# Kernel optimization log

Measured on AMD Instinct MI355X. Metric: run time of the kernel, lower is better.

Reference implementation:

```python
import math
import jax
import jax.numpy as jnp
from jax import lax
import numpy as np

D_MODEL = 1024
BATCH = 4
SEQ = 8192
DEPTH = 2

GRID_W = 64
HEAD_DIM = 64
N_BRANCH = 4
BRANCH_W = 256
Q_BLOCK = 128
ROPE_THETA = 10000.0
EPS = 1e-6
NEG_INF = -1e30

MLA_HEADS = 4
MLA_Q_LORA = 256
MLA_KV_LORA = 128
MLA_NOPE = 64
MLA_ROPE = 32
MLA_V = 64

GQA_HEADS = 4
GQA_KV_HEADS = 2

DIL_PATTERNS = ((128, 1), (512, 4), (2048, 16))
DIL_GROUPS = 3
DIL_HEADS = 4

WIN_HEADS = 4
WIN_KV_HEADS = 2
WIN_HALF = 128
WIN_BLOCK = 128

T5_BUCKETS = 32
T5_MAX_DIST = 1024
T5_HEADS = DIL_GROUPS * DIL_HEADS + WIN_HEADS

IN_WIDTHS = (
    MLA_Q_LORA, MLA_KV_LORA, MLA_ROPE,
    GQA_HEADS * HEAD_DIM, GQA_KV_HEADS * HEAD_DIM, GQA_KV_HEADS * HEAD_DIM,
    DIL_GROUPS * DIL_HEADS * HEAD_DIM, DIL_GROUPS * DIL_HEADS * HEAD_DIM, DIL_GROUPS * DIL_HEADS * HEAD_DIM,
    WIN_HEADS * HEAD_DIM, WIN_KV_HEADS * HEAD_DIM, WIN_KV_HEADS * HEAD_DIM,
    N_BRANCH * BRANCH_W,
    N_BRANCH * D_MODEL,
)
IN_WIDTH = sum(IN_WIDTHS)


def rms_norm(x, g):
    xf = x.astype(jnp.float32)
    y = xf * lax.rsqrt(jnp.mean(xf * xf, axis=-1, keepdims=True) + EPS)
    return (y * g.astype(jnp.float32)).astype(x.dtype)


def rope_angles(pos, dim):
    inv = ROPE_THETA ** (-jnp.arange(0, dim, 2, dtype=jnp.float32) / dim)
    return pos.astype(jnp.float32)[:, None] * inv[None, :]


def apply_rope(x, ang):
    half = x.shape[-1] // 2
    xf = x.astype(jnp.float32)
    cos = jnp.cos(ang)[None, :, None, :]
    sin = jnp.sin(ang)[None, :, None, :]
    x1, x2 = xf[..., :half], xf[..., half:]
    return jnp.concatenate([x1 * cos - x2 * sin, x1 * sin + x2 * cos], axis=-1).astype(x.dtype)


def axial_rope(x, ang_row, ang_col):
    half = x.shape[-1] // 2
    return jnp.concatenate([apply_rope(x[..., :half], ang_row), apply_rope(x[..., half:], ang_col)], axis=-1)


def t5_bucket(rel):
    nb = T5_BUCKETS // 2
    max_exact = nb // 2
    n = jnp.abs(rel)
    nf = jnp.maximum(n, 1).astype(jnp.float32)
    large = max_exact + (jnp.log(nf / max_exact) / math.log(T5_MAX_DIST / max_exact)
                         * (nb - max_exact)).astype(jnp.int32)
    large = jnp.minimum(large, nb - 1)
    return jnp.where(rel > 0, nb, 0) + jnp.where(n < max_exact, n, large)


def band_t5_bias(table, block, stride, head_lo, hk, g):
    offs = jnp.arange(3 * block)[None, :] - block - jnp.arange(block)[:, None]
    bias = table[t5_bucket(offs * stride)][..., head_lo:head_lo + hk * g]
    return jnp.transpose(bias, (2, 0, 1)).reshape(hk, g, block, 3 * block).astype(jnp.float32)


def dense_attention(q, k, v):
    b, s, hk, g, d = q.shape
    scale = d ** -0.5
    nblk = s // Q_BLOCK
    qb = jnp.moveaxis(q.reshape(b, nblk, Q_BLOCK, hk, g, d), 1, 0)

    def attend(q_blk):
        logits = jnp.einsum("bqkgd,bskd->bkgqs", q_blk, k).astype(jnp.float32) * scale
        p = jax.nn.softmax(logits, axis=-1).astype(v.dtype)
        return jnp.einsum("bkgqs,bskd->bqkgd", p, v)

    out = lax.map(attend, qb)
    return jnp.moveaxis(out, 0, 1).reshape(b, s, hk, g, v.shape[-1])


def banded_attention(q, k, v, half_window, block, bias, sink):
    b, L, hk, g, d = q.shape
    dv = v.shape[-1]
    scale = d ** -0.5
    nblk = -(-L // block)
    lp = nblk * block
    pad = lp - L
    qp = jnp.pad(q, ((0, 0), (0, pad), (0, 0), (0, 0), (0, 0)))
    kp = jnp.pad(k, ((0, 0), (block, block + pad), (0, 0), (0, 0)))
    vp = jnp.pad(v, ((0, 0), (block, block + pad), (0, 0), (0, 0)))
    valid = jnp.pad(jnp.ones((L,), dtype=bool), (block, block + pad)).reshape(nblk + 2, block)
    kb = kp.reshape(b, nblk + 2, block, hk, d)
    vb = vp.reshape(b, nblk + 2, block, hk, dv)
    kband = jnp.concatenate([kb[:, :-2], kb[:, 1:-1], kb[:, 2:]], axis=2)
    vband = jnp.concatenate([vb[:, :-2], vb[:, 1:-1], vb[:, 2:]], axis=2)
    kvalid = jnp.concatenate([valid[:-2], valid[1:-1], valid[2:]], axis=1)
    offs = jnp.arange(3 * block)[None, :] - block - jnp.arange(block)[:, None]
    mask = (jnp.abs(offs) <= half_window)[None, :, :] & kvalid[:, None, :]
    qb = qp.reshape(b, nblk, block, hk, g, d)
    logits = jnp.einsum("bnqkgd,bnskd->bnkgqs", qb, kband).astype(jnp.float32) * scale + bias
    logits = jnp.where(mask[None, :, None, None], logits, NEG_INF)
    m = jnp.max(logits, axis=-1, keepdims=True)
    if sink is not None:
        sk = sink.astype(jnp.float32)[None, None, :, :, None, None]
        m = jnp.maximum(m, sk)
        e = jnp.exp(logits - m)
        ssum = jnp.sum(e, axis=-1, keepdims=True) + jnp.exp(sk - m)
    else:
        e = jnp.exp(logits - m)
        ssum = jnp.sum(e, axis=-1, keepdims=True)
    p = (e / ssum).astype(v.dtype)
    out = jnp.einsum("bnkgqs,bnskd->bnqkgd", p, vband).reshape(b, lp, hk, g, dv)[:, :L]
    lse = (m + jnp.log(ssum))[..., 0]
    lse = jnp.transpose(lse, (0, 1, 4, 2, 3)).reshape(b, lp, hk, g)[:, :L]
    return out, lse


def dilated_group(q, k, v, dilation, half_steps, bias):
    b, s, h, d = q.shape
    L = s // dilation

    def to_sub(t):
        return t.reshape(b, L, dilation, h, d).transpose(0, 2, 1, 3, 4).reshape(b * dilation, L, h, d)

    out, lse = banded_attention(to_sub(q)[:, :, :, None, :], to_sub(k), to_sub(v),
                                half_steps, half_steps, bias, None)
    out = out[:, :, :, 0].reshape(b, dilation, L, h, d).transpose(0, 2, 1, 3, 4).reshape(b, s, h, d)
    lse = lse[..., 0].reshape(b, dilation, L, h).transpose(0, 2, 1, 3).reshape(b, s, h)
    return out, lse


def setup_inputs(seed: int = 0) -> dict:
    key = jax.random.key(seed)
    ks = jax.random.split(key, 16)
    f32 = jnp.float32

    def nrm(k, shape, scale):
        return jax.random.normal(k, shape, f32) * scale

    def gain(k, shape):
        return 1.0 + 0.05 * jax.random.normal(k, shape, f32)

    return {
        "x": nrm(ks[0], (BATCH, SEQ, D_MODEL), 1.0),
        "norm_g": gain(ks[1], (DEPTH, D_MODEL)),
        "w_in": nrm(ks[2], (DEPTH, D_MODEL, IN_WIDTH), D_MODEL ** -0.5),
        "mla_q_norm_g": gain(ks[3], (DEPTH, MLA_Q_LORA)),
        "mla_kv_norm_g": gain(ks[4], (DEPTH, MLA_KV_LORA)),
        "w_mla_q_up": nrm(ks[5], (DEPTH, MLA_Q_LORA, MLA_HEADS * (MLA_NOPE + MLA_ROPE)), MLA_Q_LORA ** -0.5),
        "w_mla_kv_up": nrm(ks[6], (DEPTH, MLA_KV_LORA, MLA_HEADS * (MLA_NOPE + MLA_V)), MLA_KV_LORA ** -0.5),
        "gqa_q_norm_g": gain(ks[7], (DEPTH, HEAD_DIM)),
        "gqa_k_norm_g": gain(ks[8], (DEPTH, HEAD_DIM)),
        "win_sink": nrm(ks[9], (DEPTH, WIN_HEADS), 0.5),
        "t5_table": nrm(ks[10], (T5_BUCKETS, T5_HEADS), 0.2),
        "w_branch": nrm(ks[11], (DEPTH, N_BRANCH, BRANCH_W, D_MODEL), BRANCH_W ** -0.5),
        "w_out": nrm(ks[12], (DEPTH, D_MODEL, D_MODEL), D_MODEL ** -0.5),
        "final_norm_g": gain(ks[13], (D_MODEL,)),
    }


def reference(x, norm_g, w_in, mla_q_norm_g, mla_kv_norm_g, w_mla_q_up, w_mla_kv_up,
              gqa_q_norm_g, gqa_k_norm_g, win_sink, t5_table, w_branch, w_out, final_norm_g):
    b, s, _ = x.shape
    rows = s // GRID_W
    pos = jnp.arange(s, dtype=jnp.int32)
    row_idx = jnp.repeat(jnp.arange(rows, dtype=jnp.int32), GRID_W)
    col_idx = jnp.tile(jnp.arange(GRID_W, dtype=jnp.int32), rows)
    ang_1d = rope_angles(pos, MLA_ROPE)
    ang_row = rope_angles(row_idx, HEAD_DIM // 2)
    ang_col = rope_angles(col_idx, HEAD_DIM // 2)

    dil_bias = [band_t5_bias(t5_table, w // (2 * r), r, gi * DIL_HEADS, DIL_HEADS, 1)
                for gi, (w, r) in enumerate(DIL_PATTERNS)]
    g_win = WIN_HEADS // WIN_KV_HEADS
    win_bias = band_t5_bias(t5_table, WIN_BLOCK, 1, DIL_GROUPS * DIL_HEADS, WIN_KV_HEADS, g_win)
    split_at = np.cumsum(IN_WIDTHS)[:-1].tolist()
    g_gqa = GQA_HEADS // GQA_KV_HEADS

    for l in range(DEPTH):
        xn = rms_norm(x, norm_g[l])
        proj = xn @ w_in[l]
        (a_q, a_kv, a_kr, b_q, b_k, b_v, c_q, c_k, c_v,
         d_q, d_k, d_v, gate_path, merge_logits) = jnp.split(proj, split_at, axis=-1)

        cq = rms_norm(a_q, mla_q_norm_g[l])
        qa = (cq @ w_mla_q_up[l]).reshape(b, s, MLA_HEADS, MLA_NOPE + MLA_ROPE)
        q_a = jnp.concatenate([qa[..., :MLA_NOPE], apply_rope(qa[..., MLA_NOPE:], ang_1d)], axis=-1)
        ckv = rms_norm(a_kv, mla_kv_norm_g[l])
        kv = (ckv @ w_mla_kv_up[l]).reshape(b, s, MLA_HEADS, MLA_NOPE + MLA_V)
        k_rope = apply_rope(a_kr[:, :, None, :], ang_1d)
        k_a = jnp.concatenate([kv[..., :MLA_NOPE],
                               jnp.broadcast_to(k_rope, (b, s, MLA_HEADS, MLA_ROPE))], axis=-1)
        y_a = dense_attention(q_a[:, :, :, None, :], k_a, kv[..., MLA_NOPE:]).reshape(b, s, MLA_HEADS * MLA_V)

        q_b = axial_rope(rms_norm(b_q.reshape(b, s, GQA_HEADS, HEAD_DIM), gqa_q_norm_g[l]), ang_row, ang_col)
        k_b = axial_rope(rms_norm(b_k.reshape(b, s, GQA_KV_HEADS, HEAD_DIM), gqa_k_norm_g[l]), ang_row, ang_col)
        y_b = dense_attention(q_b.reshape(b, s, GQA_KV_HEADS, g_gqa, HEAD_DIM), k_b,
                              b_v.reshape(b, s, GQA_KV_HEADS, HEAD_DIM)).reshape(b, s, GQA_HEADS * HEAD_DIM)

        cq5 = c_q.reshape(b, s, DIL_GROUPS, DIL_HEADS, HEAD_DIM)
        ck5 = c_k.reshape(b, s, DIL_GROUPS, DIL_HEADS, HEAD_DIM)
        cv5 = c_v.reshape(b, s, DIL_GROUPS, DIL_HEADS, HEAD_DIM)
        outs, lses = [], []
        for gi, (w, r) in enumerate(DIL_PATTERNS):
            o, lse = dilated_group(cq5[:, :, gi], ck5[:, :, gi], cv5[:, :, gi], r, w // (2 * r), dil_bias[gi])
            outs.append(o)
            lses.append(lse)
        alpha = jax.nn.softmax(jnp.stack(lses, axis=0), axis=0)
        y_c = jnp.sum(alpha[..., None] * jnp.stack(outs, axis=0).astype(jnp.float32), axis=0)
        y_c = y_c.astype(x.dtype).reshape(b, s, DIL_HEADS * HEAD_DIM)

        y_d, _ = banded_attention(d_q.reshape(b, s, WIN_KV_HEADS, g_win, HEAD_DIM),
                                  d_k.reshape(b, s, WIN_KV_HEADS, HEAD_DIM),
                                  d_v.reshape(b, s, WIN_KV_HEADS, HEAD_DIM),
                                  WIN_HALF, WIN_BLOCK, win_bias,
                                  win_sink[l].reshape(WIN_KV_HEADS, g_win))
        y_d = y_d.reshape(b, s, WIN_HEADS * HEAD_DIM)

        y = jnp.concatenate([y_a, y_b, y_c, y_d], axis=-1) * jax.nn.silu(gate_path)
        branch = jnp.einsum("bsnc,ncd->bsnd", y.reshape(b, s, N_BRANCH, BRANCH_W), w_branch[l])
        gates = jax.nn.sigmoid(merge_logits.reshape(b, s, N_BRANCH, D_MODEL))
        x = x + jnp.sum(gates * branch, axis=2) @ w_out[l]

    return rms_norm(x, final_norm_g)
```

## Files before the change

### kernel.hip

```cpp
#include <hip/hip_runtime.h>
#include <hip/hip_cooperative_groups.h>
#include <cstdio>
namespace cg = cooperative_groups;

typedef unsigned short bf16_t;
using bf16x8 = __attribute__((ext_vector_type(8))) short;
using f32x4 = __attribute__((ext_vector_type(4))) float;
using u32x4 = __attribute__((ext_vector_type(4))) unsigned;
using f32x16 = __attribute__((ext_vector_type(16))) float;
using bf16x4 = __attribute__((ext_vector_type(4))) short;
#define DI __device__ __forceinline__

constexpr int SEQ = 8192;
constexpr int PW = 4864;
constexpr int C_BQ = 0, C_BK = 256, C_BV = 384, C_CQ = 512, C_CK = 1280, C_CV = 2048, C_DQ = 2816, C_DK = 3072,
              C_DV = 3200, C_GATE = 3328, C_AQ = 4352, C_AKV = 4608, C_AKR = 4736;
constexpr int C_MERGED = 512;

struct Params {
  const float* x; const float* norm_g; const float* w_in; const float* q_norm_g; const float* kv_norm_g;
  const float* w_q_up; const float* w_kv_up; const float* gq_g; const float* gk_g; const float* sink;
  const float* t5; const float* w_branch; const float* w_out; const float* final_g;
  float* out; char* ws;
};
// ... 87 lines not shown
}

DI void prep_item(const Params& p, int item, float* tile) {
  if (item < 5584) {
    int l = item / 2792, r = item % 2792;
    const float* src; int ld, K, mode, t; bf16_t* dst; const float* rs = nullptr;
    if (r < 1216) { t = r; src = p.w_in + (size_t)l * 1024 * 8864; ld = 8864; K = 1024; mode = 0; dst = P_W1T + (size_t)l * 4864 * 1024; }
    else if (r < 2240) { t = r - 1216; src = p.w_in + (size_t)l * 1024 * 8864; ld = 8864; K = 1024; mode = 1; dst = P_WMT + (size_t)l * 4096 * 1024; }
    else if (r < 2496) { t = r - 2240; src = p.w_out + (size_t)l * 1024 * 1024; ld = 1024; K = 1024; mode = 2; dst = P_WOT + (size_t)l * 1024 * 1024; }
    else if (r < 2752) { t = r - 2496; int n = t >> 6; t &= 63; src = p.w_branch + (size_t)(l * 4 + n) * 256 * 1024; ld = 1024; K = 256; mode = 2; dst = P_WBT + (size_t)(l * 4 + n) * 1024 * 256; }
    else if (r < 2776) { t = r - 2752; src = p.w_q_up + (size_t)l * 256 * 384; ld = 384; K = 256; mode = 3; dst = P_WQT + (size_t)l * 384 * 256; rs = p.q_norm_g + l * 256; }
    else { t = r - 2776; src = p.w_kv_up + (size_t)l * 128 * 512; ld = 512; K = 128; mode = 2; dst = P_WKVT + (size_t)l * 512 * 128; rs = p.kv_norm_g + l * 128; }
    int kt = K / 64;
    conv_tile(src, ld, K, dst, (t / kt) * 64, (t % kt) * 64, mode, rs, tile);
  } else if (item < 5584 + 512) {
    int idx = (item - 5584) * 256 + otid();
    int pos = idx >> 4, i = idx & 15;
    double invd = 1.0;
    for (int k = 0; k < i; ++k) invd *= 0.5623413251903491;
    float inv = (float)invd;
    float ang = (float)pos * inv;
    double a = (double)ang;
    double kq = rint(a * 0.15915494309189535);
    double r = a - kq * 6.283185307179586;
    double r2 = r * r, ts = r, tc = 1.0, sn = r, cs = 1.0;
    for (int k = 1; k <= 14; ++k) {
      tc = -tc * r2 / (double)((2 * k - 1) * (2 * k));
      ts = -ts * r2 / (double)((2 * k) * (2 * k + 1));
      cs += tc; sn += ts;
    }
    P_ROPE[pos * 32 + i] = (float)cs;
    P_ROPE[pos * 32 + 16 + i] = (float)sn;
  } else {
    for (int e = otid(); e < 12 * 129; e += 256) {
      int gh = e / 129, off = e % 129 - 64; int g = gh >> 2;
      int r = g == 0 ? 1 : (g == 1 ? 4 : 16);
      P_LUTC[e] = p.t5[t5_bucket(off * r) * 16 + gh] * LOG2E;
    }
    for (int e = otid(); e < 4 * 257; e += 256) {
      int hq = e / 257, off = e % 257 - 128;
      P_LUTD[e] = p.t5[t5_bucket(off) * 16 + 12 + hq] * LOG2E;
    }
  }
}

DI void norm_rows_bf16(const float* __restrict__ src, const float* __restrict__ g, bf16_t* __restrict__ dst, int item) {
  const int lane = otid() & 63, wid = otid() >> 6;
  for (int i = 0; i < 8; ++i) {
    size_t row = (size_t)item * 32 + wid * 8 + i;
    const float4* s = (const float4*)(src + row * 1024);
    float4 v[4]; float ss = 0.f;
#pragma unroll
    for (int j = 0; j < 4; ++j) { v[j] = s[lane + 64 * j]; ss += v[j].x * v[j].x + v[j].y * v[j].y + v[j].z * v[j].z + v[j].w * v[j].w; }
    ss = wave_sum(ss);
    float sc = rsqrtf(ss * (1.0f / 1024.0f) + 1e-6f);
#pragma unroll
    for (int j = 0; j < 4; ++j) {
      float4 gg = ((const float4*)g)[lane + 64 * j];
      uint2 o; o.x = pack2(v[j].x * sc * gg.x, v[j].y * sc * gg.y); o.y = pack2(v[j].z * sc * gg.z, v[j].w * sc * gg.w);
      *(uint2*)(dst + row * 1024 + (lane + 64 * j) * 4) = o;
    }
  }
}
DI void norm_rows_f32(float* io, const float* __restrict__ g, int item) {
  const int lane = otid() & 63, wid = otid() >> 6;
  for (int i = 0; i < 8; ++i) {
    size_t row = (size_t)item * 32 + wid * 8 + i;
    float4* s = (float4*)(io + row * 1024);
    float4 v[4]; float ss = 0.f;
#pragma unroll
    for (int j = 0; j < 4; ++j) { v[j] = s[lane + 64 * j]; ss += v[j].x * v[j].x + v[j].y * v[j].y + v[j].z * v[j].z + v[j].w * v[j].w; }
    ss = wave_sum(ss);
    float sc = rsqrtf(ss * (1.0f / 1024.0f) + 1e-6f);
#pragma unroll
    for (int j = 0; j < 4; ++j) {
      float4 gg = ((const float4*)g)[lane + 64 * j];
      float4 o; o.x = v[j].x * sc * gg.x; o.y = v[j].y * sc * gg.y; o.z = v[j].z * sc * gg.z; o.w = v[j].w * sc * gg.w;
      s[lane + 64 * j] = o;
    }
  }
}

constexpr int LLD = 72;
constexpr int GST = 128 * LLD;
template <int NT>
DI void gemm_mainloop(f32x4 (&acc)[4][NT], const bf16_t* A, int lda, const bf16_t* Bt, int ldb, int K, bf16_t* sA, bf16_t* sB) {
  constexpr int NB = NT;
  const int tid = otid(), lane = tid & 63, wid = tid >> 6;
  const int wm = wid >> 1, wn = wid & 1, fr = lane & 15, fq = lane >> 4;
  u32x4 ra[4], rb[NB];
  const int nk = K >> 6;
  const bf16_t* ap = A + (size_t)(tid >> 3) * lda + (tid & 7) * 8;
  const bf16_t* bp = Bt + (size_t)(tid >> 3) * ldb + (tid & 7) * 8;
  const int so = (tid >> 3) * LLD + (tid & 7) * 8;
#define GLOAD(ko) do { \
    _Pragma("unroll") for (int i = 0; i < 4; ++i) ra[i] = *(const u32x4*)(ap + (size_t)(32 * i) * lda + (ko)); \
    _Pragma("unroll") for (int i = 0; i < NB; ++i) rb[i] = *(const u32x4*)(bp + (size_t)(32 * i) * ldb + (ko)); } while (0)
#define GSTORE(st) do { \
    _Pragma("unroll") for (int i = 0; i < 4; ++i) *(u32x4*)(sA + (st) * GST + so + 32 * i * LLD) = ra[i]; \
    _Pragma("unroll") for (int i = 0; i < NB; ++i) *(u32x4*)(sB + (st) * GST + so + 32 * i * LLD) = rb[i]; } while (0)
  __syncthreads();
  GLOAD(0); GSTORE(0);
  if (nk > 1) GLOAD(64);
  __syncthreads();
  for (int kt = 0; kt < nk; ++kt) {
    const int cur = kt & 1;
    if (kt + 1 < nk) { GSTORE(cur ^ 1); if (kt + 2 < nk) GLOAD((kt + 2) * 64); }
    const bf16_t* cA = sA + cur * GST; const bf16_t* cB = sB + cur * GST;
#pragma unroll
    for (int ks = 0; ks < 2; ++ks) {
      bf16x8 af[4], bfr[NT];
#pragma unroll
      for (int mi = 0; mi < 4; ++mi) af[mi] = *(const bf16x8*)(cA + (wm * 64 + mi * 16 + fr) * LLD + ks * 32 + fq * 8);
#pragma unroll
      for (int ni = 0; ni < NT; ++ni) bfr[ni] = *(const bf16x8*)(cB + (wn * NT * 16 + ni * 16 + fr) * LLD + ks * 32 + fq * 8);
#pragma unroll
      for (int mi = 0; mi < 4; ++mi)
#pragma unroll
        for (int ni = 0; ni < NT; ++ni) acc[mi][ni] = __builtin_amdgcn_mfma_f32_16x16x32_bf16(bfr[ni], af[mi], acc[mi][ni], 0, 0, 0);
    }
    __syncthreads();
  }
#undef GLOAD
#undef GSTORE
}
template <int NT>
DI void zero_acc(f32x4 (&acc)[4][NT]) {
#pragma unroll
  for (int mi = 0; mi < 4; ++mi)
#pragma unroll
    for (int ni = 0; ni < NT; ++ni) acc[mi][ni] = f32x4{0.f, 0.f, 0.f, 0.f};
}

DI void inproj_tile(const Params& p, int l, int tile, char* smem) {
  bf16_t* sA = (bf16_t*)smem; bf16_t* sB = sA + 2 * GST;
  const int mt = tile & 255, nt = tile >> 8;
  f32x4 acc[4][4]; zero_acc<4>(acc);
  gemm_mainloop<4>(acc, P_XN + (size_t)mt * 128 * 1024, 1024, P_W1T + ((size_t)l * 4864 + nt * 128) * 1024, 1024, 1024, sA, sB);
  const int lane = otid() & 63, wid = otid() >> 6, wm = wid >> 1, wn = wid & 1, fr = lane & 15, fq = lane >> 4;
#pragma unroll
  for (int mi = 0; mi < 4; ++mi)
#pragma unroll
    for (int ni = 0; ni < 4; ++ni) {
      size_t row = (size_t)mt * 128 + wm * 64 + mi * 16 + fr; int col = nt * 128 + wn * 64 + ni * 16 + fq * 4;
      uint2 o; o.x = pack2(acc[mi][ni][0], acc[mi][ni][1]); o.y = pack2(acc[mi][ni][2], acc[mi][ni][3]);
      *(uint2*)(P_PROJ + row * PW + col) = o;
    }
}

DI void row_scales(const bf16_t* A, int lda, int K, float* sRow) {
  const int row = otid() >> 1, half = otid() & 1;
  const int per = K >> 1;
  const bf16_t* a = A + (size_t)row * lda + half * per;
  float ss = 0.f;
  for (int c = 0; c < per; c += 8) {
    uint4 u = *(const uint4*)(a + c);
    float f;
    f = BLO(u.x); ss += f * f; f = BHI(u.x); ss += f * f; f = BLO(u.y); ss += f * f; f = BHI(u.y); ss += f * f;
    f = BLO(u.z); ss += f * f; f = BHI(u.z); ss += f * f; f = BLO(u.w); ss += f * f; f = BHI(u.w); ss += f * f;
  }
  ss += __shfl_xor(ss, 1);
  if (half == 0) sRow[row] = rsqrtf(ss / (float)K + 1e-6f);
}
DI void mla_item(const Params& p, int l, int item, char* smem) {
  bf16_t* sA = (bf16_t*)smem; bf16_t* sB = sA + 2 * GST; float* sRow = (float*)(sB + 2 * GST);
  const int lane = otid() & 63, wid = otid() >> 6, wm = wid >> 1, wn = wid & 1, fr = lane & 15, fq = lane >> 4;
  if (item < 768) {
    const int mt = item & 255, nt = item >> 8;
    const bf16_t* A = P_PROJ + (size_t)mt * 128 * PW + C_AQ;
    __syncthreads();
    row_scales(A, PW, 256, sRow);
    f32x4 acc[4][4]; zero_acc<4>(acc);
    gemm_mainloop<4>(acc, A, PW, P_WQT + ((size_t)l * 384 + nt * 128) * 256, 256, 256, sA, sB);
    if (nt < 2) {
#pragma unroll
      for (int mi = 0; mi < 4; ++mi)
#pragma unroll
        for (int ni = 0; ni < 4; ++ni) {
          int rl = wm * 64 + mi * 16 + fr; size_t t = (size_t)mt * 128 + rl; float s = sRow[rl] * QS96;
          int c = nt * 128 + wn * 64 + ni * 16 + fq * 4; int h = c >> 6, d = c & 63;
          uint2 o; o.x = pack2(acc[mi][ni][0] * s, acc[mi][ni][1] * s); o.y = pack2(acc[mi][ni][2] * s, acc[mi][ni][3] * s);
          *(uint2*)(P_QA + t * 384 + h * 96 + d) = o;
        }
    } else {
#pragma unroll
      for (int mi = 0; mi < 4; ++mi)
#pragma unroll
        for (int np = 0; np < 2; ++np) {
          int rl = wm * 64 + mi * 16 + fr; size_t t = (size_t)mt * 128 + rl; float s = sRow[rl] * QS96;
          int pos = (int)(t & (SEQ - 1)); int h = wn * 2 + np;
          const float* cs = P_ROPE + pos * 32 + fq * 4;
          float o1[4], o2[4];
#pragma unroll
          for (int j = 0; j < 4; ++j) {
            float x1 = acc[mi][np * 2][j] * s, x2 = acc[mi][np * 2 + 1][j] * s; float c = cs[j], sn = cs[16 + j];
            o1[j] = x1 * c - x2 * sn; o2[j] = x1 * sn + x2 * c;
          }
          uint2 a; a.x = pack2(o1[0], o1[1]); a.y = pack2(o1[2], o1[3]);
          uint2 b; b.x = pack2(o2[0], o2[1]); b.y = pack2(o2[2], o2[3]);
          *(uint2*)(P_QA + t * 384 + h * 96 + 64 + fq * 4) = a;
          *(uint2*)(P_QA + t * 384 + h * 96 + 80 + fq * 4) = b;
        }
    }
  } else if (item < 768 + 1024) {
    const int it = item - 768; const int mt = it & 255, h = it >> 8;
    const bf16_t* A = P_PROJ + (size_t)mt * 128 * PW + C_AKV;
    __syncthreads();
    row_scales(A, PW, 128, sRow);
    f32x4 acc[4][4]; zero_acc<4>(acc);
    gemm_mainloop<4>(acc, A, PW, P_WKVT + ((size_t)l * 512 + h * 128) * 128, 128, 128, sA, sB);
#pragma unroll
    for (int mi = 0; mi < 4; ++mi)
#pragma unroll
      for (int ni = 0; ni < 4; ++ni) {
        int rl = wm * 64 + mi * 16 + fr; size_t t = (size_t)mt * 128 + rl; float s = sRow[rl];
        int d = ni * 16 + fq * 4;
        uint2 o; o.x = pack2(acc[mi][ni][0] * s, acc[mi][ni][1] * s); o.y = pack2(acc[mi][ni][2] * s, acc[mi][ni][3] * s);
        if (wn == 0) *(uint2*)(P_KA + t * 384 + h * 96 + d) = o;
        else *(uint2*)(P_VA + t * 256 + h * 64 + d) = o;
      }
  } else {
    const int it = item - 1792;
    const int half = lane >> 5, pl = lane & 31;
    for (int i = 0; i < 32; ++i) {
      size_t t = (size_t)it * 128 + wid * 32 + i; int pos = (int)(t & (SEQ - 1));
      bf16_t* row = P_PROJ + t * PW;
#pragma unroll
      for (int s3 = 0; s3 < 3; ++s3) {
        int slot = s3 * 2 + half;
        bf16_t* hp = row + (slot < 4 ? C_BQ + slot * 64 : C_BK + (slot - 4) * 64);
        const float* g = (slot < 4 ? p.gq_g : p.gk_g) + l * 64;
        int d1, fi, ap;
        if (pl < 16) { d1 = pl; fi = pl; ap = pos >> 6; } else { d1 = 32 + (pl - 16); fi = pl - 16; ap = pos & 63; }
        float x1 = bf2f(hp[d1]), x2 = bf2f(hp[d1 + 16]);
        float ss = x1 * x1 + x2 * x2;
#pragma unroll
        for (int o = 16; o; o >>= 1) ss += __shfl_xor(ss, o);
        float sc = rsqrtf(ss * (1.0f / 64.0f) + 1e-6f);
        if (slot < 4) sc *= QS64;
        x1 = x1 * sc * g[d1]; x2 = x2 * sc * g[d1 + 16];
        float c = P_ROPE[ap * 32 + fi], sn = P_ROPE[ap * 32 + 16 + fi];
        hp[d1] = f2bf(x1 * c - x2 * sn); hp[d1 + 16] = f2bf(x1 * sn + x2 * c);
      }
      if (lane < 16) {
        float x1 = bf2f(row[C_AKR + lane]), x2 = bf2f(row[C_AKR + 16 + lane]);
        float c = P_ROPE[pos * 32 + lane], sn = P_ROPE[pos * 32 + 16 + lane];
        bf16_t o1 = f2bf(x1 * c - x2 * sn), o2 = f2bf(x1 * sn + x2 * c);
#pragma unroll
        for (int h = 0; h < 4; ++h) { P_KA[t * 384 + h * 96 + 64 + lane] = o1; P_KA[t * 384 + h * 96 + 80 + lane] = o2; }
      }
    }
  }
}

#define MFMA32(a, b, c) __builtin_amdgcn_mfma_f32_32x32x16_bf16((a), (b), (c), 0, 0, 0)
template <int OFF> DI bf16x4 tr_read(unsigned addr) {
  bf16x4 r; asm volatile("ds_read_b64_tr_b16 %0, %1 offset:%2" : "=&v"(r) : "v"(addr), "i"(OFF) : "memory"); return r;
}
DI float half_swap_max(float v) {
  auto rr = __builtin_amdgcn_permlane32_swap(__float_as_uint(v), __float_as_uint(v), false, false);
  return fmaxf(__uint_as_float(rr[0]), __uint_as_float(rr[1]));
}
DI float half_swap_sum(float v) {
  auto rr = __builtin_amdgcn_permlane32_swap(__float_as_uint(v), __float_as_uint(v), false, false);
  return __uint_as_float(rr[0]) + __uint_as_float(rr[1]);
}
DI bf16x8 pack8(const f32x16& p, int base) {
  u32x4 w = {pack2(p[base + 0], p[base + 1]), pack2(p[base + 2], p[base + 3]), pack2(p[base + 4], p[base + 5]), pack2(p[base + 6], p[base + 7])};
  return __builtin_bit_cast(bf16x8, w);
}
template <int DB, int VLD> DI void pv_block(f32x16& o, unsigned vb, bf16x8 pb0, bf16x8 pb1, bf16x8 pb2, bf16x8 pb3) {
  constexpr int RB = VLD * 2;
  bf16x4 l0 = tr_read<0 * RB + 64 * DB>(vb), h0 = tr_read<8 * RB + 64 * DB>(vb);
  bf16x4 l1 = tr_read<16 * RB + 64 * DB>(vb), h1 = tr_read<24 * RB + 64 * DB>(vb);
  bf16x4 l2 = tr_read<32 * RB + 64 * DB>(vb), h2 = tr_read<40 * RB + 64 * DB>(vb);
  bf16x4 l3 = tr_read<48 * RB + 64 * DB>(vb), h3 = tr_read<56 * RB + 64 * DB>(vb);
  asm volatile("s_waitcnt lgkmcnt(0)" ::: "memory"); __builtin_amdgcn_sched_barrier(0);
  o = MFMA32(__builtin_shufflevector(l0, h0, 0, 1, 2, 3, 4, 5, 6, 7), pb0, o);
  o = MFMA32(__builtin_shufflevector(l1, h1, 0, 1, 2, 3, 4, 5, 6, 7), pb1, o);
  o = MFMA32(__builtin_shufflevector(l2, h2, 0, 1, 2, 3, 4, 5, 6, 7), pb2, o);
  o = MFMA32(__builtin_shufflevector(l3, h3, 0, 1, 2, 3, 4, 5, 6, 7), pb3, o);
}
DI f32x16 splat16(float v) { f32x16 r;
#pragma unroll
  for (int i = 0; i < 16; ++i) r[i] = v;
  return r; }

template <int DQK>
DI void attn_dense_mfma(const bf16_t* Qb, int ldq, const bf16_t* Kb, int ldk, const bf16_t* Vb, int ldv, bf16_t* gate_io, char* smem, bool store) {
  constexpr int NS = DQK / 16, KLD = DQK + 8, VLD = 72, CPR = DQK / 8, NKC = (64 * CPR) / 256;
  constexpr int KBYTES = 64 * KLD * 2, VBYTES = 64 * VLD * 2;
  char* sKc = smem; char* sVc = smem + 2 * KBYTES;
  const int tid = otid(), lane = tid & 63, wid = tid >> 6, r = lane & 31, h = lane >> 5;
  bf16x8 qf[NS];
#pragma unroll
  for (int s = 0; s < NS; ++s) qf[s] = *(const bf16x8*)(Qb + (size_t)(wid * 32 + r) * ldq + 16 * s + 8 * h);
  int krow[NKC], kcc[NKC];
#pragma unroll
  for (int i = 0; i < NKC; ++i) { int c = tid + 256 * i; krow[i] = c / CPR; kcc[i] = c % CPR; }
  const int vrow0 = tid >> 3, vcc = tid & 7;
  u32x4 rk[NKC], rv[2];
#define DLOAD(k0) do { \
    _Pragma("unroll") for (int i = 0; i < NKC; ++i) rk[i] = *(const u32x4*)(Kb + (size_t)((k0) + krow[i]) * ldk + kcc[i] * 8); \
    rv[0] = *(const u32x4*)(Vb + (size_t)((k0) + vrow0) * ldv + vcc * 8); \
    rv[1] = *(const u32x4*)(Vb + (size_t)((k0) + vrow0 + 32) * ldv + vcc * 8); } while (0)
#define DSTORE(st) do { \
    _Pragma("unroll") for (int i = 0; i < NKC; ++i) *(u32x4*)(sKc + (st) * KBYTES + (krow[i] * KLD + kcc[i] * 8) * 2) = rk[i]; \
    *(u32x4*)(sVc + (st) * VBYTES + (vrow0 * VLD + vcc * 8) * 2) = rv[0]; \
    *(u32x4*)(sVc + (st) * VBYTES + ((vrow0 + 32) * VLD + vcc * 8) * 2) = rv[1]; } while (0)
  const unsigned vb0 = (unsigned)(size_t)sVc + (unsigned)(((4 * h + ((lane & 15) >> 2)) * VLD + 16 * ((lane >> 4) & 1) + 4 * (lane & 3)) * 2);
  f32x16 o0 = splat16(0.f), o1 = splat16(0.f);
  float m_run = 0.f, l_run = 0.f;
  __syncthreads();
  DLOAD(0); DSTORE(0);
  __syncthreads();
  constexpr int NT = SEQ / 64;
  for (int j = 0; j < NT; ++j) {
    const int cur = j & 1;
    if (j + 1 < NT) DLOAD((j + 1) * 64);
    const bf16_t* sK = (const bf16_t*)(sKc + cur * KBYTES);
    f32x16 p0 = splat16(0.f), p1 = splat16(0.f);
#pragma unroll
    for (int s = 0; s < NS; ++s) {
      bf16x8 k0 = *(const bf16x8*)(sK + r * KLD + 16 * s + 8 * h);
      bf16x8 k1 = *(const bf16x8*)(sK + (32 + r) * KLD + 16 * s + 8 * h);
      p0 = MFMA32(k0, qf[s], p0);
      p1 = MFMA32(k1, qf[s], p1);
    }
    float pm = fmaxf(p0[0], p1[0]);
#pragma unroll
    for (int i = 1; i < 16; ++i) pm = fmaxf(pm, fmaxf(p0[i], p1[i]));
    pm = half_swap_max(pm) - m_run;
    if (j == 0 || __any(pm > 8.0f)) {
      float delta;
      if (j == 0) delta = pm;
      else {
        delta = fmaxf(pm, 0.f);
        float alpha = __builtin_amdgcn_exp2f(-delta);
        l_run *= alpha;
#pragma unroll
        for (int i = 0; i < 16; ++i) { o0[i] *= alpha; o1[i] *= alpha; }
      }
      m_run += delta;
    }
    float ls = 0.f;
#pragma unroll
    for (int i = 0; i < 16; ++i) { p0[i] = __builtin_amdgcn_exp2f(p0[i] - m_run); p1[i] = __builtin_amdgcn_exp2f(p1[i] - m_run); ls += p0[i] + p1[i]; }
    l_run += ls;
    bf16x8 pb0 = pack8(p0, 0), pb1 = pack8(p0, 8), pb2 = pack8(p1, 0), pb3 = pack8(p1, 8);
    const unsigned vb = vb0 + cur * VBYTES;
    pv_block<0, VLD>(o0, vb, pb0, pb1, pb2, pb3);
    pv_block<1, VLD>(o1, vb, pb0, pb1, pb2, pb3);
    if (j + 1 < NT) DSTORE(cur ^ 1);
    __syncthreads();
  }
#undef DLOAD
#undef DSTORE
  if (!store) return;
  const float inv = 1.0f / half_swap_sum(l_run);
  bf16_t* grow = gate_io + (size_t)(wid * 32 + r) * PW;
#pragma unroll
  for (int db = 0; db < 2; ++db)
#pragma unroll
    for (int g4 = 0; g4 < 4; ++g4) {
      bf16_t* gp = grow + 32 * db + 8 * g4 + 4 * h;
      uint2 u = *(const uint2*)gp;
      float g[4] = {BLO(u.x), BHI(u.x), BLO(u.y), BHI(u.y)};
      float y[4];
#pragma unroll
      for (int e = 0; e < 4; ++e) { float ov = db == 0 ? o0[4 * g4 + e] : o1[4 * g4 + e]; y[e] = ov * inv * g[e] / (1.0f + __expf(-g[e])); }
      uint2 w; w.x = pack2(y[0], y[1]); w.y = pack2(y[2], y[3]);
      *(uint2*)gp = w;
    }
}
DI void dense_item(const Params& p, int combo, int qblk, char* smem, bool store) {
  const int br = combo >> 4, bh = combo & 15, b = bh >> 2, h = bh & 3;
  const size_t t0 = (size_t)b * SEQ + qblk * 128;
  bf16_t* gate_io = P_PROJ + t0 * PW + C_GATE + br * 256 + h * 64;
  if (br == 0)
    attn_dense_mfma<96>(P_QA + t0 * 384 + h * 96, 384, P_KA + (size_t)b * SEQ * 384 + h * 96, 384, P_VA + (size_t)b * SEQ * 256 + h * 64, 256, gate_io, smem, store);
  else
    attn_dense_mfma<64>(P_PROJ + t0 * PW + C_BQ + h * 64, PW, P_PROJ + (size_t)b * SEQ * PW + C_BK + (h >> 1) * 64, PW,
                        P_PROJ + (size_t)b * SEQ * PW + C_BV + (h >> 1) * 64, PW, gate_io, smem, store);
}

template <int W, bool SINK>
DI void attn_band_mfma(const bf16_t* Qb, size_t ldq, const bf16_t* Kb, const bf16_t* Vb, size_t ldk, int L, int i0,
                       const float* lut_g, float sink2, bf16_t* outp, size_t ldo, float* lse_out, size_t ldl, char* smem) {
  constexpr int NS = 4, KLD = 72, VLD = 72, NTW = (128 + 2 * W) / 64, LUTN = 2 * W + 1;
  constexpr int KBYTES = 64 * KLD * 2, VBYTES = 64 * VLD * 2;
  char* sKc = smem; char* sVc = smem + 2 * KBYTES; float* sLut = (float*)(smem + 2 * KBYTES + 2 * VBYTES);
  const int tid = otid(), lane = tid & 63, wid = tid >> 6, r = lane & 31, h = lane >> 5;
  __syncthreads();
  for (int e = tid; e < LUTN; e += 256) sLut[e] = lut_g[e];
  const int qi = i0 + wid * 32 + r;
  bf16x8 qf[NS];
#pragma unroll
  for (int s = 0; s < NS; ++s) qf[s] = *(const bf16x8*)(Qb + (size_t)qi * ldq + 16 * s + 8 * h);
  const int srow = tid >> 3, scc = tid & 7;
  u32x4 rk[2], rv[2];
#define BLOAD(k0) do { \
    rk[0] = *(const u32x4*)(Kb + (size_t)((k0) + srow) * ldk + scc * 8); rk[1] = *(const u32x4*)(Kb + (size_t)((k0) + srow + 32) * ldk + scc * 8); \
    rv[0] = *(const u32x4*)(Vb + (size_t)((k0) + srow) * ldk + scc * 8); rv[1] = *(const u32x4*)(Vb + (size_t)((k0) + srow + 32) * ldk + scc * 8); } while (0)
#define BSTORE(st) do { \
    *(u32x4*)(sKc + (st) * KBYTES + (srow * KLD + scc * 8) * 2) = rk[0]; *(u32x4*)(sKc + (st) * KBYTES + ((srow + 32) * KLD + scc * 8) * 2) = rk[1]; \
    *(u32x4*)(sVc + (st) * VBYTES + (srow * VLD + scc * 8) * 2) = rv[0]; *(u32x4*)(sVc + (st) * VBYTES + ((srow + 32) * VLD + scc * 8) * 2) = rv[1]; } while (0)
  const unsigned vb0 = (unsigned)(size_t)sVc + (unsigned)(((4 * h + ((lane & 15) >> 2)) * VLD + 16 * ((lane >> 4) & 1) + 4 * (lane & 3)) * 2);
  f32x16 o0 = splat16(0.f), o1 = splat16(0.f);
  float m_run = SINK ? sink2 : 0.f, l_run = (SINK && h == 0) ? 1.f : 0.f;
  bool seen = SINK;
  f32x16 negm = splat16(-m_run);
  const int lo = (i0 == 0) ? W / 64 : 0, hi = (i0 + 128 >= L) ? NTW - W / 64 : NTW;
  BLOAD(i0 - W + 64 * lo); BSTORE(0);
  __syncthreads();
  for (int j = lo; j < hi; ++j) {
    const int cur = (j - lo) & 1, k0 = i0 - W + 64 * j;
    if (j + 1 < hi) BLOAD(k0 + 64);
    const bf16_t* sK = (const bf16_t*)(sKc + cur * KBYTES);
    f32x16 p0 = negm, p1 = negm;
#pragma unroll
    for (int s = 0; s < NS; ++s) {
      bf16x8 k0f = *(const bf16x8*)(sK + r * KLD + 16 * s + 8 * h);
      bf16x8 k1f = *(const bf16x8*)(sK + (32 + r) * KLD + 16 * s + 8 * h);
      p0 = MFMA32(k0f, qf[s], p0);
      p1 = MFMA32(k1f, qf[s], p1);
    }
    const int offb = k0 + 4 * h - qi + W;
    float pm = -1e30f;
#pragma unroll
    for (int i = 0; i < 16; ++i) {
      int idx0 = offb + (i & 3) + 8 * (i >> 2), idx1 = idx0 + 32;
      int c0 = min(max(idx0, 0), 2 * W), c1 = min(max(idx1, 0), 2 * W);
      float b0 = sLut[c0], b1 = sLut[c1];
      p0[i] = ((unsigned)idx0 <= (unsigned)(2 * W)) ? p0[i] + b0 : -1e30f;
      p1[i] = ((unsigned)idx1 <= (unsigned)(2 * W)) ? p1[i] + b1 : -1e30f;
      pm = fmaxf(pm, fmaxf(p0[i], p1[i]));
    }
    pm = half_swap_max(pm);
    const bool has = pm > -1e29f;
    float delta = 0.f;
    if (has) { if (!seen) delta = pm; else if (pm > 8.0f) delta = pm; }
    if (__any(delta != 0.f)) {
      float alpha = seen ? __builtin_amdgcn_exp2f(-delta) : 1.0f;
      l_run *= alpha; m_run += delta;
#pragma unroll
      for (int i = 0; i < 16; ++i) { o0[i] *= alpha; o1[i] *= alpha; p0[i] -= delta; p1[i] -= delta; }
      negm = splat16(-m_run);
    }
    seen = seen || has;
    float ls = 0.f;
#pragma unroll
    for (int i = 0; i < 16; ++i) { p0[i] = __builtin_amdgcn_exp2f(p0[i]); p1[i] = __builtin_amdgcn_exp2f(p1[i]); ls += p0[i] + p1[i]; }
    l_run += ls;
    bf16x8 pb0 = pack8(p0, 0), pb1 = pack8(p0, 8), pb2 = pack8(p1, 0), pb3 = pack8(p1, 8);
    const unsigned vb = vb0 + cur * VBYTES;
    pv_block<0, VLD>(o0, vb, pb0, pb1, pb2, pb3);
    pv_block<1, VLD>(o1, vb, pb0, pb1, pb2, pb3);
    if (j + 1 < hi) BSTORE(cur ^ 1);
    __syncthreads();
  }
#undef BLOAD
#undef BSTORE
  const float ltot = half_swap_sum(l_run);
  const float inv = 1.0f / ltot;
  bf16_t* orow = outp + (size_t)qi * ldo;
  if (!SINK && h == 0) lse_out[(size_t)qi * ldl] = m_run + __log2f(ltot);
#pragma unroll
  for (int db = 0; db < 2; ++db)
#pragma unroll
    for (int g4 = 0; g4 < 4; ++g4) {
      bf16_t* gp = orow + 32 * db + 8 * g4 + 4 * h;
      float y[4];
// ... 127 lines not shown
#pragma unroll
    for (unsigned j = 0; j < 16; ++j) { const unsigned c = xb_ld(&bar[XB_XCNT(j)]); sum += c; cnt += (c > 0u) ? 1u : 0u; mine = (j == x) ? c : mine; }
    if (sum == G) break;
    __builtin_amdgcn_s_sleep(1);
    if ((++sp & 255u) == 0u) { if (xb_ld(&bar[XB_TMO])) break; if (sp > XB_SPIN_CAP) { atomicAdd(&bar[XB_TMO], 1u); break; } }
  }
  nloc = mine > 0u ? mine : 1u; nx = cnt > 0u ? cnt : 1u;
}
DI void xcd_barrier(const XcdBarrier& b) {
  asm volatile("s_waitcnt vmcnt(0)" ::: "memory");
  __syncthreads();
  if (threadIdx.x == 0) {
    unsigned* bar = b.bar;
    __builtin_amdgcn_s_waitcnt(0);
    unsigned nloc = b.st[0], nx = b.st[1];
    if (nloc == 0u) { xcd_barrier_complete(bar, b.x, nloc, nx); b.st[0] = nloc; b.st[1] = nx; }
    const unsigned old = xb_add(&bar[XB_XSUB(b.x)], 1u);
    const unsigned gen = old / nloc;
    if (old + 1u == (gen + 1u) * nloc) {
      __builtin_amdgcn_fence(__ATOMIC_RELEASE, "agent");
      asm volatile("s_waitcnt vmcnt(0)" ::: "memory");
      const unsigned og = xb_add(&bar[XB_TOP], 1u);
      const unsigned tg = og / nx;
      if (og + 1u == (tg + 1u) * nx) xb_add(&bar[XB_TOPGEN], 1u);
      else XB_SPIN(xb_ld(&bar[XB_TOPGEN]) == tg, bar);
      __builtin_amdgcn_fence(__ATOMIC_ACQUIRE, "agent");
      xb_add(&bar[XB_XGEN(b.x)], 1u);
      asm volatile("s_waitcnt vmcnt(0)" ::: "memory");
    } else {
      XB_SPIN(xb_ld(&bar[XB_XGEN(b.x)]) == gen, bar);
      __builtin_amdgcn_fence(__ATOMIC_ACQUIRE, "agent");
      asm volatile("s_waitcnt vmcnt(0)" ::: "memory");
    }
  }
  __syncthreads();
}

DI void run_phase(const Params& p, int ph, char* smem, bool never) {
  const int G = gridDim.x, B = blockIdx.x;
  if (ph == 0) {
    for (int i = B; i < 6097; i += G) prep_item(p, i, (float*)smem);
    for (int i = B; i < 1024; i += G) norm_rows_bf16(p.x, p.norm_g, P_XN, i);
  } else if (ph == 14) {
    for (int i = B; i < 1024; i += G) norm_rows_f32(p.out, p.final_g, i);
  } else if (ph == 7) {
    for (int i = B; i < 1024; i += G) norm_rows_bf16(p.out, p.norm_g + 1024, P_XN, i);
  } else {
    const int l = ph > 7 ? 1 : 0; const int s = ph > 7 ? ph - 8 : ph - 1;
    const int xcd = B & 7, lb = B >> 3, nl = G >> 3;
    if (s == 0) {
      for (int w = lb; w < 64 * 20; w += nl) {
        const int it = w >> 6, l64 = w & 63, a = it / 5, gn = it % 5;
        const int mt = 8 * (xcd + 8 * a) + (l64 & 7), nt = 8 * gn + (l64 >> 3);
        if (nt < 38) inproj_tile(p, l, nt * 256 + mt, smem);
      }
    }
    else if (s == 1) { for (int i = B; i < 2048; i += G) mla_item(p, l, i, smem); }
    else if (s == 2) {
#ifdef REP_DENSE
      for (int w = lb; w < 256; w += nl) dense_item(p, xcd + 8 * (w >> 6), w & 63, smem, never);
#endif
      for (int w = lb; w < 256; w += nl) dense_item(p, xcd + 8 * (w >> 6), w & 63, smem, true);
      for (int i = B; i < 4096; i += G) band_item(p, l, i, smem);
    }
    else if (s == 3) { combine_c(p); }
    else if (s == 4) {
      for (int w = lb; w < 64 * 8; w += nl) {
        const int it = w >> 6, l64 = w & 63, a = it >> 1, gn = it & 1;
        const int mt = 8 * (xcd + 8 * a) + (l64 & 7), nt = 8 * gn + (l64 >> 3);
        merge_tile(p, l, nt * 256 + mt, smem);
      }
    }
    else {
      for (int w = lb; w < 64 * 4; w += nl) {
        const int a = w >> 6, l64 = w & 63;
        const int mt = 8 * (xcd + 8 * a) + (l64 & 7), nt = l64 >> 3;
        outproj_tile(p, l, nt * 256 + mt, smem);
      }
    }
  }
}

__global__ void __launch_bounds__(256, 2) mega(Params p, int ph_lo, int ph_hi) {
  __shared__ __attribute__((aligned(16))) char smem[74240];
  __shared__ uint4 xb_words;
  cg::grid_group grid = cg::this_grid();
  if (threadIdx.x == 0) xb_words = make_uint4(0u, 0u, 0u, 0u);
  __syncthreads();
  XcdBarrier xb = xcd_barrier_post((unsigned*)(p.ws + OFF_BAR), (volatile LAS unsigned*)&xb_words);
  if (ph_hi == 12345) grid.sync();
  for (int ph = ph_lo; ph < ph_hi; ++ph) {
    run_phase(p, ph, smem, ph_hi == 12345);
    if (ph + 1 < ph_hi) xcd_barrier(xb);
  }
}

extern "C" void kernel_launch(void* const* d_in, const int* in_sizes, int n_in, void* d_out, int out_size, void* d_ws,
                              size_t ws_size, hipStream_t stream) {
  Params p{};
  p.x = (const float*)d_in[0]; p.norm_g = (const float*)d_in[1]; p.w_in = (const float*)d_in[2];
  p.q_norm_g = (const float*)d_in[3]; p.kv_norm_g = (const float*)d_in[4]; p.w_q_up = (const float*)d_in[5];
  p.w_kv_up = (const float*)d_in[6]; p.gq_g = (const float*)d_in[7]; p.gk_g = (const float*)d_in[8];
  p.sink = (const float*)d_in[9]; p.t5 = (const float*)d_in[10]; p.w_branch = (const float*)d_in[11];
  p.w_out = (const float*)d_in[12]; p.final_g = (const float*)d_in[13];
  p.out = (float*)d_out;
  p.ws = (char*)d_ws;
  if (WS_NEED > ws_size) { fprintf(stderr, "workspace too small: need %zu have %zu\n", (size_t)WS_NEED, ws_size); return; }

  static int grid_blocks = 0;
  if (!grid_blocks) {
    int dev = 0, cus = 0, per_cu = 0;
    hipGetDevice(&dev);
    hipDeviceGetAttribute(&cus, hipDeviceAttributeMultiprocessorCount, dev);
    hipOccupancyMaxActiveBlocksPerMultiprocessor(&per_cu, mega, 256, 0);
    if (per_cu < 1) per_cu = 1;
    if (per_cu > 2) per_cu = 2;
    grid_blocks = cus * per_cu;
  }
  hipMemsetAsync((char*)d_ws + OFF_BAR, 0, 16384, stream);
  int lo = 0, hi = 15;
  void* args[] = {&p, &lo, &hi};
  hipError_t e = hipLaunchCooperativeKernel((void*)mega, dim3(grid_blocks), dim3(256), args, 0, stream);
  if (e != hipSuccess) fprintf(stderr, "cooperative launch failed: %s (grid %d)\n", hipGetErrorString(e), grid_blocks);
}
```

Measured before the change: 5.428 ms.

## Swizzle GEMM shared tiles, unroll k-loop by two, widen V row pitch

```diff
diff --git a/kernel.hip b/kernel.hip
--- a/kernel.hip
+++ b/kernel.hip
@@ -193,47 +193,50 @@
 }
 
 constexpr int LLD = 72;
-constexpr int GST = 128 * LLD;
+constexpr int GST = 128 * 64;
 template <int NT>
 DI void gemm_mainloop(f32x4 (&acc)[4][NT], const bf16_t* A, int lda, const bf16_t* Bt, int ldb, int K, bf16_t* sA, bf16_t* sB) {
   constexpr int NB = NT;
   const int tid = otid(), lane = tid & 63, wid = tid >> 6;
   const int wm = wid >> 1, wn = wid & 1, fr = lane & 15, fq = lane >> 4;
-  u32x4 ra[4], rb[NB];
+  u32x4 ra0[4], rb0[NB], ra1[4], rb1[NB];
   const int nk = K >> 6;
   const bf16_t* ap = A + (size_t)(tid >> 3) * lda + (tid & 7) * 8;
   const bf16_t* bp = Bt + (size_t)(tid >> 3) * ldb + (tid & 7) * 8;
-  const int so = (tid >> 3) * LLD + (tid & 7) * 8;
-#define GLOAD(ko) do { \
-    _Pragma("unroll") for (int i = 0; i < 4; ++i) ra[i] = *(const u32x4*)(ap + (size_t)(32 * i) * lda + (ko)); \
-    _Pragma("unroll") for (int i = 0; i < NB; ++i) rb[i] = *(const u32x4*)(bp + (size_t)(32 * i) * ldb + (ko)); } while (0)
-#define GSTORE(st) do { \
-    _Pragma("unroll") for (int i = 0; i < 4; ++i) *(u32x4*)(sA + (st) * GST + so + 32 * i * LLD) = ra[i]; \
-    _Pragma("unroll") for (int i = 0; i < NB; ++i) *(u32x4*)(sB + (st) * GST + so + 32 * i * LLD) = rb[i]; } while (0)
-  __syncthreads();
-  GLOAD(0); GSTORE(0);
-  if (nk > 1) GLOAD(64);
-  __syncthreads();
-  for (int kt = 0; kt < nk; ++kt) {
-    const int cur = kt & 1;
-    if (kt + 1 < nk) { GSTORE(cur ^ 1); if (kt + 2 < nk) GLOAD((kt + 2) * 64); }
-    const bf16_t* cA = sA + cur * GST; const bf16_t* cB = sB + cur * GST;
-#pragma unroll
-    for (int ks = 0; ks < 2; ++ks) {
-      bf16x8 af[4], bfr[NT];
-#pragma unroll
-      for (int mi = 0; mi < 4; ++mi) af[mi] = *(const bf16x8*)(cA + (wm * 64 + mi * 16 + fr) * LLD + ks * 32 + fq * 8);
-#pragma unroll
-      for (int ni = 0; ni < NT; ++ni) bfr[ni] = *(const bf16x8*)(cB + (wn * NT * 16 + ni * 16 + fr) * LLD + ks * 32 + fq * 8);
-#pragma unroll
-      for (int mi = 0; mi < 4; ++mi)
-#pragma unroll
-        for (int ni = 0; ni < NT; ++ni) acc[mi][ni] = __builtin_amdgcn_mfma_f32_16x16x32_bf16(bfr[ni], af[mi], acc[mi][ni], 0, 0, 0);
-    }
+  const int so = (tid >> 3) * 64 + (((tid & 7) ^ ((tid >> 4) & 7)) * 8);
+  const int fsw = fr >> 1;
+#define GLOAD(RA, RB, ko) do { \
+    _Pragma("unroll") for (int i = 0; i < 4; ++i) RA[i] = *(const u32x4*)(ap + (size_t)(32 * i) * lda + (ko)); \
+    _Pragma("unroll") for (int i = 0; i < NB; ++i) RB[i] = *(const u32x4*)(bp + (size_t)(32 * i) * ldb + (ko)); } while (0)
+#define GSTORE(RA, RB, st) do { \
+    _Pragma("unroll") for (int i = 0; i < 4; ++i) *(u32x4*)(sA + (st) * GST + so + 32 * i * 64) = RA[i]; \
+    _Pragma("unroll") for (int i = 0; i < NB; ++i) *(u32x4*)(sB + (st) * GST + so + 32 * i * 64) = RB[i]; } while (0)
+#define GCOMPUTE(st) do { \
+    const bf16_t* cA = sA + (st) * GST; const bf16_t* cB = sB + (st) * GST; \
+    _Pragma("unroll") for (int ks = 0; ks < 2; ++ks) { \
+      bf16x8 af[4], bfr[NT]; \
+      _Pragma("unroll") for (int mi = 0; mi < 4; ++mi) af[mi] = *(const bf16x8*)(cA + (wm * 64 + mi * 16 + fr) * 64 + (((ks * 4 + fq) ^ fsw) * 8)); \
+      _Pragma("unroll") for (int ni = 0; ni < NT; ++ni) bfr[ni] = *(const bf16x8*)(cB + (wn * NT * 16 + ni * 16 + fr) * 64 + (((ks * 4 + fq) ^ fsw) * 8)); \
+      _Pragma("unroll") for (int mi = 0; mi < 4; ++mi) \
+        _Pragma("unroll") for (int ni = 0; ni < NT; ++ni) acc[mi][ni] = __builtin_amdgcn_mfma_f32_16x16x32_bf16(bfr[ni], af[mi], acc[mi][ni], 0, 0, 0); \
+    } } while (0)
+  __syncthreads();
+  GLOAD(ra0, rb0, 0); GSTORE(ra0, rb0, 0);
+  GLOAD(ra1, rb1, 64);
+  if (nk > 2) GLOAD(ra0, rb0, 128);
+  __syncthreads();
+  for (int kt = 0; kt < nk; kt += 2) {
+    GSTORE(ra1, rb1, 1);
+    if (kt + 3 < nk) GLOAD(ra1, rb1, (kt + 3) * 64);
+    GCOMPUTE(0);
+    __syncthreads();
+    if (kt + 2 < nk) { GSTORE(ra0, rb0, 0); if (kt + 4 < nk) GLOAD(ra0, rb0, (kt + 4) * 64); }
+    GCOMPUTE(1);
     __syncthreads();
   }
 #undef GLOAD
 #undef GSTORE
+#undef GCOMPUTE
 }
 template <int NT>
 DI void zero_acc(f32x4 (&acc)[4][NT]) {
@@ -399,7 +402,7 @@
 
 template <int DQK>
 DI void attn_dense_mfma(const bf16_t* Qb, int ldq, const bf16_t* Kb, int ldk, const bf16_t* Vb, int ldv, bf16_t* gate_io, char* smem, bool store) {
-  constexpr int NS = DQK / 16, KLD = DQK + 8, VLD = 72, CPR = DQK / 8, NKC = (64 * CPR) / 256;
+  constexpr int NS = DQK / 16, KLD = DQK + 8, VLD = 96, CPR = DQK / 8, NKC = (64 * CPR) / 256;
   constexpr int KBYTES = 64 * KLD * 2, VBYTES = 64 * VLD * 2;
   char* sKc = smem; char* sVc = smem + 2 * KBYTES;
   const int tid = otid(), lane = tid & 63, wid = tid >> 6, r = lane & 31, h = lane >> 5;
@@ -498,7 +501,7 @@
 template <int W, bool SINK>
 DI void attn_band_mfma(const bf16_t* Qb, size_t ldq, const bf16_t* Kb, const bf16_t* Vb, size_t ldk, int L, int i0,
                        const float* lut_g, float sink2, bf16_t* outp, size_t ldo, float* lse_out, size_t ldl, char* smem) {
-  constexpr int NS = 4, KLD = 72, VLD = 72, NTW = (128 + 2 * W) / 64, LUTN = 2 * W + 1;
+  constexpr int NS = 4, KLD = 72, VLD = 96, NTW = (128 + 2 * W) / 64, LUTN = 2 * W + 1;
   constexpr int KBYTES = 64 * KLD * 2, VBYTES = 64 * VLD * 2;
   char* sKc = smem; char* sVc = smem + 2 * KBYTES; float* sLut = (float*)(smem + 2 * KBYTES + 2 * VBYTES);
   const int tid = otid(), lane = tid & 63, wid = tid >> 6, r = lane & 31, h = lane >> 5;
@@ -792,7 +795,7 @@
 }
 
 __global__ void __launch_bounds__(256, 2) mega(Params p, int ph_lo, int ph_hi) {
-  __shared__ __attribute__((aligned(16))) char smem[74240];
+  __shared__ __attribute__((aligned(16))) char smem[66048];
   __shared__ uint4 xb_words;
   cg::grid_group grid = cg::this_grid();
   if (threadIdx.x == 0) xb_words = make_uint4(0u, 0u, 0u, 0u);
```

Measured after the change: 5.305 ms. -2.3%, faster.
